# Optimization experiments

Measured on AMD Instinct MI355X. Metric: run time of the kernel, lower is better.

## Reference

```python
"""Hybrid streaming-encoder trunk: DEPTH interleaved layers, final RMSNorm.

Layer i (token mixer = i mod 2: 0 -> short gated conv, 1 -> multi-scale pooling):
  x += 1/2 * SwiGLU(RMSNorm(x))                      (macaron half-step FFN #1)
  h  = RMSNorm(x); z = h @ W_in   (one combined projection, columns split into
       mixer channels | 4-head memory cross-attention queries)
  x += concat([mixer(z_mix), memxattn(z_q, RMSNorm(mem))]) @ W_out
  x += 1/2 * SwiGLU(RMSNorm(x))                      (macaron half-step FFN #2)
Output: RMSNorm(x).
Inputs: x (BATCH, SEQ, D_MODEL) f32, mem (BATCH, N_MEM, D_MODEL) f32, weights.
Output: (BATCH, SEQ, D_MODEL).
All sequence mixing is causal per frame (hence chunk-causal for CHUNK=64).
"""
import jax, jax.numpy as jnp
from jax import lax

D_MODEL = 1024
BATCH = 4
SEQ = 8192
DEPTH = 2

N_MIXERS = 2
N_MEM = 256
XATTN_HEADS = 4
XATTN_HEAD_DIM = 64
XATTN_WIDTH = XATTN_HEADS * XATTN_HEAD_DIM
MIX_WIDTH = D_MODEL - XATTN_WIDTH
CONV_WIDTH = 3
POOL_WINDOWS = (2, 4, 8, 16)
POOL_GROUPS = len(POOL_WINDOWS)
POOL_GROUP_DIM = MIX_WIDTH // POOL_GROUPS
D_FF = 2816
RMS_EPS = 1e-6
N_LAYERS_A = (DEPTH + 1) // 2
N_LAYERS_B = DEPTH // 2


def rms_norm(x, g):
    xf = x.astype(jnp.float32)
    y = xf * lax.rsqrt(jnp.mean(xf * xf, axis=-1, keepdims=True) + RMS_EPS)
    return (y * g.astype(jnp.float32)).astype(x.dtype)


def swiglu(h, w_gu, w_down):
    g, u = jnp.split(h @ w_gu, 2, axis=-1)
    return (jax.nn.silu(g) * u) @ w_down


def causal_short_conv(u, w):
    s = u.shape[1]
    up = jnp.pad(u, ((0, 0), (CONV_WIDTH - 1, 0), (0, 0)))
    y = w[0] * up[:, 0:s]
    for k in range(1, CONV_WIDTH):
        y = y + w[k] * up[:, k:k + s]
    return y


def multiscale_pool(p, w_group, scale):
    s = p.shape[1]
    pos = jnp.arange(s, dtype=jnp.float32)[None, :, None]
    outs = []
    for gi, win in enumerate(POOL_WINDOWS):
        pg = p[..., gi * POOL_GROUP_DIM:(gi + 1) * POOL_GROUP_DIM]
        pf = pg.astype(jnp.float32)
        csum = jnp.cumsum(pf, axis=1)
        cfull = jnp.pad(csum, ((0, 0), (1, 0), (0, 0)))
        lower = jnp.pad(cfull[:, :s - win + 1], ((0, 0), (win - 1, 0), (0, 0)))
        count = jnp.minimum(pos + 1.0, float(win))
        mean = (csum - lower) / count
        outs.append(((mean - pf).astype(p.dtype)) @ w_group[gi])
    return jnp.concatenate(outs, axis=-1) * scale


def mem_cross_attn(q, mem_h, w_kv):
    b, s, _ = q.shape
    k, v = jnp.split(mem_h @ w_kv, 2, axis=-1)
    qh = q.reshape(b, s, XATTN_HEADS, XATTN_HEAD_DIM)
    kh = k.reshape(b, N_MEM, XATTN_HEADS, XATTN_HEAD_DIM)
    vh = v.reshape(b, N_MEM, XATTN_HEADS, XATTN_HEAD_DIM)
    scores = jnp.einsum('bshd,bmhd->bhsm', qh, kh).astype(jnp.float32) * (XATTN_HEAD_DIM ** -0.5)
    probs = jax.nn.softmax(scores, axis=-1).astype(q.dtype)
    out = jnp.einsum('bhsm,bmhd->bshd', probs, vh)
    return out.reshape(b, s, XATTN_WIDTH)


def setup_inputs(seed: int = 0) -> dict:
    key = jax.random.key(seed)
    ks = jax.random.split(key, 24)
    f32 = jnp.float32

    def nrm(k, shape, scale):
        return jax.random.normal(k, shape, f32) * scale

    def gain(k, shape):
        return 1.0 + 0.05 * jax.random.normal(k, shape, f32)

    return {
        "x": jax.random.normal(ks[0], (BATCH, SEQ, D_MODEL), f32),
        "mem": jax.random.normal(ks[1], (BATCH, N_MEM, D_MODEL), f32),
        "ffn1_norm": gain(ks[2], (DEPTH, D_MODEL)),
        "ffn1_w_gu": nrm(ks[3], (DEPTH, D_MODEL, 2 * D_FF), D_MODEL ** -0.5),
        "ffn1_w_down": nrm(ks[4], (DEPTH, D_FF, D_MODEL), D_FF ** -0.5),
        "mix_norm": gain(ks[5], (DEPTH, D_MODEL)),
        "mem_norm": gain(ks[6], (DEPTH, D_MODEL)),
        "w_kv": nrm(ks[7], (DEPTH, D_MODEL, 2 * XATTN_WIDTH), D_MODEL ** -0.5),
        "w_out": nrm(ks[8], (DEPTH, D_MODEL, D_MODEL), D_MODEL ** -0.5),
        "conv_w_in": nrm(ks[9], (N_LAYERS_A, D_MODEL, 3 * MIX_WIDTH + XATTN_WIDTH), D_MODEL ** -0.5),
        "conv_w": nrm(ks[10], (N_LAYERS_A, CONV_WIDTH, MIX_WIDTH), CONV_WIDTH ** -0.5),
        "pool_w_in": nrm(ks[11], (N_LAYERS_B, D_MODEL, MIX_WIDTH + XATTN_WIDTH), D_MODEL ** -0.5),
        "pool_w_group": nrm(ks[12], (N_LAYERS_B, POOL_GROUPS, POOL_GROUP_DIM, POOL_GROUP_DIM), POOL_GROUP_DIM ** -0.5),
        "pool_scale": 1.0 + 0.1 * jax.random.normal(ks[13], (N_LAYERS_B, MIX_WIDTH), f32),
        "ffn2_norm": gain(ks[14], (DEPTH, D_MODEL)),
        "ffn2_w_gu": nrm(ks[15], (DEPTH, D_MODEL, 2 * D_FF), D_MODEL ** -0.5),
        "ffn2_w_down": nrm(ks[16], (DEPTH, D_FF, D_MODEL), D_FF ** -0.5),
        "final_norm": gain(ks[17], (D_MODEL,)),
    }


def reference(x, mem, ffn1_norm, ffn1_w_gu, ffn1_w_down, mix_norm, mem_norm, w_kv, w_out,
              conv_w_in, conv_w, pool_w_in, pool_w_group, pool_scale,
              ffn2_norm, ffn2_w_gu, ffn2_w_down, final_norm):
    ia = 0
    ib = 0
    for i in range(DEPTH):
        x = x + 0.5 * swiglu(rms_norm(x, ffn1_norm[i]), ffn1_w_gu[i], ffn1_w_down[i])
        h = rms_norm(x, mix_norm[i])
        mem_h = rms_norm(mem, mem_norm[i])
        if i % N_MIXERS == 0:
            z = h @ conv_w_in[ia]
            gate_b = z[..., :MIX_WIDTH]
            gate_c = z[..., MIX_WIDTH:2 * MIX_WIDTH]
            val = z[..., 2 * MIX_WIDTH:3 * MIX_WIDTH]
            q = z[..., 3 * MIX_WIDTH:]
            mix = gate_b * causal_short_conv(gate_c * val, conv_w[ia])
            ia += 1
        else:
            z = h @ pool_w_in[ib]
            mix = multiscale_pool(z[..., :MIX_WIDTH], pool_w_group[ib], pool_scale[ib])
            q = z[..., MIX_WIDTH:]
            ib += 1
        att = mem_cross_attn(q, mem_h, w_kv[i])
        x = x + jnp.concatenate([mix, att], axis=-1) @ w_out[i]
        x = x + 0.5 * swiglu(rms_norm(x, ffn2_norm[i]), ffn2_w_gu[i], ffn2_w_down[i])
    return rms_norm(x, final_norm)
```

## Files before the change

kernel.hip:

```cpp
#include <hip/hip_runtime.h>
#include <hip/hip_cooperative_groups.h>
#include <cstdio>
#include <cstdint>
namespace cg = cooperative_groups;
#ifndef PROBE
#define PROBE 0
#endif
#ifndef K_ALIGN
#define K_ALIGN true
#endif
#ifndef RELAX_EPI
#define RELAX_EPI false
#endif
#ifndef USE_PRE
#define USE_PRE true
#endif
#ifndef K_SP2_RESID
#define K_SP2_RESID K_SP2
#endif
#ifndef PG8_WGM
#define PG8_WGM 8
#endif
#ifndef K_SP2
#define K_SP2 true
// ... 12 lines not shown
__host__ __device__ __forceinline__ void stage_rc(int b, int& R, int& C) { const int st = b / 1024, sb = b % 1024, swz = sb ^ (((sb >> 9) & 1) << 5); R = (st >> 1) * 16 + swz / 64; C = (st & 1) * 32 + (swz % 64) / 2; }
__host__ __device__ __forceinline__ int perm32(int rho) { const int n = rho >> 4, i = rho & 15; return 8 * (i >> 2) + 4 * n + (i & 3); }

struct Unit { int pm, pn; };
struct Gemm { const bf16_t* A; const bf16_t* Bt; int M, N, K; };

struct StaticOrder {
    int nM, nN, nwg, G, c;
    __host__ __device__ void init(int M, int N, int G_, int c_) { nM = M / BM; nN = N / BM; nwg = nM * nN; G = G_; c = c_; }
    __host__ __device__ bool next(int i, Unit& u) const {
        const long L = (long)i * G + c; if (L >= nwg) return false;
        int wgid = (int)L; { const int q = nwg / NXCD, r = nwg % NXCD, xcd = wgid % NXCD, off = wgid / NXCD; wgid = (xcd < r ? xcd * (q + 1) : r * (q + 1) + (xcd - r) * q) + off; }
        const int nig = WGM * nN, gid = wgid / nig, fm = gid * WGM, gsz = (nM - fm) < WGM ? (nM - fm) : WGM;
        u.pm = fm + ((wgid % nig) % gsz); u.pn = (wgid % nig) / gsz; return true;
    }
    __device__ __forceinline__ void a_ready(const Unit&) const {}
    __device__ __forceinline__ void done(const Unit&) const {}
};

__device__ __forceinline__ unsigned cvt_pk_bf16(float lo, float hi) { unsigned r; asm volatile("v_cvt_pk_bf16_f32 %0, %1, %2" : "=v"(r) : "v"(lo), "v"(hi)); return r; }
typedef float f32x2 __attribute__((ext_vector_type(2)));
constexpr float RMS_EPS = 1e-6f;
constexpr float SSQ_FX = 1024.0f;
__device__ __forceinline__ float rstd_from_bits(unsigned bits) { return __builtin_amdgcn_rsqf((float)bits * (1.0f / (1024.0f * SSQ_FX)) + RMS_EPS); }
__device__ __forceinline__ float rstd_of(const float* ssq, int row) { return rstd_from_bits(((const unsigned*)ssq)[row]); }

template <bool OUT8, bool IN8 = false> struct EpiSwigluT {
    static constexpr bool FP8 = IN8, PERM = true, AFTER_DRAIN = false, PRE = USE_PRE; static constexpr int NST = 8;
    bf16_t* O; const float* ssq; int ldo;
    __device__ __forceinline__ void operator()(const f32x4 (&acc)[2][2][4][2], const Unit& u, int wr, int wc, int fr, int fq, const PG8_LAS float* rs) const {
        const int row0 = u.pm * BM + wr * 64 + fr, col0 = u.pn * HALF + wc * 32 + 8 * fq;
        float rr[2][4];
#pragma unroll
        for (int ai = 0; ai < 2; ++ai)
#pragma unroll
            for (int m = 0; m < 4; ++m) rr[ai][m] = USE_PRE ? rs[wr * 64 + fr + ai * HALF + m * 16] : rstd_of(ssq, row0 + ai * HALF + m * 16);
#pragma unroll
        for (int ai = 0; ai < 2; ++ai)
#pragma unroll
            for (int m = 0; m < 4; ++m) {
                const int row = row0 + ai * HALF + m * 16;
                const float r = IN8 ? rr[ai][m] * (1.0f / 32.0f) : rr[ai][m];
                const float k1 = -1.4426950408889634f * r, r2 = r * r;
                unsigned w[4]; f32x2 hh[2][2];
#pragma unroll
                for (int n = 0; n < 2; ++n)
#pragma unroll
// ... 123 lines not shown
                        u32x4 w; w.x = cvt_pk_bf16(v0[0], v0[1]); w.y = cvt_pk_bf16(v0[2], v0[3]); w.z = cvt_pk_bf16(v1[0], v1[1]); w.w = cvt_pk_bf16(v1[2], v1[3]);
                        *(u32x4*)(O + (size_t)(row0 + ai * HALF + m * 16) * 1792 + col0 + bj * HALF) = w; } }
        }
    }
};
struct EpiNull {
    static constexpr bool FP8 = false, PERM = true, AFTER_DRAIN = false, PRE = false; static constexpr int NST = 0;
    float* sink;
    __device__ __forceinline__ void operator()(const f32x4 (&acc)[2][2][4][2], const Unit& u, int wr, int wc, int fr, int fq, const PG8_LAS float*) const {
        float t = 0.f;
#pragma unroll
        for (int ai = 0; ai < 2; ++ai)
#pragma unroll
            for (int bj = 0; bj < 2; ++bj)
#pragma unroll
                for (int m = 0; m < 4; ++m)
#pragma unroll
                    for (int n = 0; n < 2; ++n) t += (acc[ai][bj][m][n][0] + acc[ai][bj][m][n][1]) + (acc[ai][bj][m][n][2] + acc[ai][bj][m][n][3]);
        if (t == 123456.78125f) sink[u.pm * 256 + fr] = t;
    }
};
typedef EpiSwigluT<false> EpiSwiglu; typedef EpiSwigluT<true> EpiSwiglu8; typedef EpiSwigluT<true, true> EpiSwiglu88; typedef EpiSwigluT<false, true> EpiSwiglu08; typedef EpiResidT<false> EpiResid; typedef EpiResidT<true> EpiResid8;
template <class Epi, class Sched, bool ALIGN_EPI = false, bool SP2 = false>
__device__ __forceinline__ void gemm_phase(PG8_LAS unsigned char* lds, PG8_LAS float* rs, const Gemm g, const Sched& S, const Epi& E) {
    int tid = threadIdx.x; asm volatile("" : "+v"(tid));
    const int wid = __builtin_amdgcn_readfirstlane(tid >> 6), lane = tid & 63, wr = wid >> 2, wc = wid & 3, fr = lane & 15, fq = lane >> 4;
    const int K = g.K, nt = K / BK;
    unsigned voffA, voffB;
    { int R, C; stage_rc(tid * 16, R, C); const int Rb = Epi::PERM ? ((R & ~31) + perm32(R & 31)) : R;
        voffA = (unsigned)(R * K + C) * 2u; voffB = (unsigned)(Rb * K + C) * 2u; }
    const size_t qstep = (size_t)64 * K * 2;
    const size_t kstep = (size_t)(BK * 2);
    const size_t hstep = (size_t)HALF * K * 2;
    const size_t tstep = 2 * hstep;
    const unsigned ldsw = (unsigned)wid * 1024u;
    const int aoff = lds_byte(wr * 64 + fr, fq * 8), boff = lds_byte(wc * 32 + fr, fq * 8);
#define PG8_SA(b, h) (((b) * 2 + (h)) * HTB)
#define PG8_SB(b, h) ((4 + (b) * 2 + (h)) * HTB)
#define PG8_STAGE(bufoff, gbase, voff) do { _Pragma("unroll") for (int _i = 0; _i < 2; ++_i) \
        __builtin_amdgcn_global_load_lds((const unsigned*)((const char*)(gbase) + _i * qstep + (voff)), (PG8_LAS unsigned*)(lds + (bufoff) + ldsw + _i * 8192), 16, 0, 0); } while (0)
#define PG8_LDA(dst, b, h) do { _Pragma("unroll") for (int m = 0; m < 4; ++m) _Pragma("unroll") for (int k = 0; k < 2; ++k) dst[m][k] = *(const PG8_LAS bf16x8*)(lds + PG8_SA(b, h) + aoff + m * 2048 + k * 1024); } while (0)
#define PG8_LDB(dst, b, h) do { _Pragma("unroll") for (int n = 0; n < 2; ++n) _Pragma("unroll") for (int k = 0; k < 2; ++k) dst[n][k] = *(const PG8_LAS bf16x8*)(lds + PG8_SB(b, h) + boff + n * 2048 + k * 1024); } while (0)
#define PG8_CAT8(x, y) __builtin_shufflevector(__builtin_bit_cast(v4i_t, (x)), __builtin_bit_cast(v4i_t, (y)), 0, 1, 2, 3, 4, 5, 6, 7)
#define PG8_MMA(ai, bj, At, Bt) do { __builtin_amdgcn_s_setprio(1); \
        if constexpr (Epi::FP8) {   \
            _Pragma("unroll") for (int m = 0; m < 4; ++m) _Pragma("unroll") for (int n = 0; n < 2; ++n) \
                asm volatile("v_mfma_scale_f32_16x16x128_f8f6f4 %0, %1, %2, %0, %3, %3 op_sel_hi:[0,0,0]" : "+v"(acc[ai][bj][m][n]) : "v"(PG8_CAT8(Bt[n][0], Bt[n][1])), "v"(PG8_CAT8(At[m][0], At[m][1])), "v"(sc8));   \
        } else { \
            _Pragma("unroll") for (int m = 0; m < 4; ++m) _Pragma("unroll") for (int n = 0; n < 2; ++n) _Pragma("unroll") for (int k = 0; k < 2; ++k) \
                acc[ai][bj][m][n] = __builtin_amdgcn_mfma_f32_16x16x32_bf16(Bt[n][k], At[m][k], acc[ai][bj][m][n], 0, 0, 0); } \
        __builtin_amdgcn_s_setprio(0); } while (0)
#define PG8_WAIT_V(n) asm volatile("s_waitcnt vmcnt(" #n ")" ::: "memory")
#define PG8_WAIT_VN(N) asm volatile("s_waitcnt vmcnt(%0)" :: "n"(N) : "memory")
#define PG8_WAIT_L(n) asm volatile("s_waitcnt lgkmcnt(" #n ")" ::: "memory")
#define PG8_BAR __builtin_amdgcn_s_barrier()
#define PG8_SCHED __builtin_amdgcn_sched_barrier(0)
    Unit cur, nxt; int ui = 0;
    if (!S.next(0, cur)) return;
    f32x4 acc[2][2][4][2];
#pragma unroll
    for (int a = 0; a < 2; ++a)
#pragma unroll
        for (int b = 0; b < 2; ++b)
#pragma unroll
            for (int m = 0; m < 4; ++m)
#pragma unroll
                for (int n = 0; n < 2; ++n) acc[a][b][m][n] = (f32x4){0.f, 0.f, 0.f, 0.f};
    bf16x8 At[4][2], B0[2][2], B1[2][2];
    const unsigned sc8 = 0x7f7f7f7fu; (void)sc8;
    const char* cA = (const char*)g.A + (size_t)cur.pm * tstep; const char* cB = (const char*)g.Bt + (size_t)cur.pn * tstep;
    S.a_ready(cur);
    float pre = 1.0f;
#define PG8_PRELOAD(u) do { if constexpr (Epi::PRE) { if (E.ssq) { const float* _p = E.ssq + (u).pm * BM + (tid & (BM - 1)); asm volatile("global_load_dword %0, %1, off" : "=v"(pre) : "v"(_p) : "memory"); } } } while (0)
    PG8_PRELOAD(cur);
    if constexpr (SP2) {
        PG8_STAGE(PG8_SB(0, 0), cB, voffB); PG8_STAGE(PG8_SB(0, 1), cB + hstep, voffB); PG8_STAGE(PG8_SA(0, 0), cA, voffA); PG8_STAGE(PG8_SA(0, 1), cA + hstep, voffA);
        if (wr == 1) PG8_BAR;
        PG8_WAIT_V(2); PG8_BAR;
        PG8_STAGE(PG8_SB(1, 0), cB + kstep, voffB); PG8_STAGE(PG8_SA(1, 0), cA + kstep, voffA); PG8_STAGE(PG8_SB(1, 1), cB + hstep + kstep, voffB);
        PG8_WAIT_V(6); PG8_BAR;
    } else {
        PG8_STAGE(PG8_SB(0, 0), cB, voffB); PG8_STAGE(PG8_SA(0, 0), cA, voffA); PG8_STAGE(PG8_SB(0, 1), cB + hstep, voffB); PG8_STAGE(PG8_SA(0, 1), cA + hstep, voffA);
        if (wr == 1) PG8_BAR;
        PG8_WAIT_V(4); PG8_BAR;
        PG8_STAGE(PG8_SB(1, 0), cB + kstep, voffB); PG8_STAGE(PG8_SA(1, 0), cA + kstep, voffA); PG8_STAGE(PG8_SB(1, 1), cB + hstep + kstep, voffB);
        PG8_WAIT_V(6); PG8_BAR;
    }
    for (;;) {
        const bool has_next = S.next(ui + 1, nxt);
        const char* nA = has_next ? (const char*)g.A + (size_t)nxt.pm * tstep : cA; const char* nB = has_next ? (const char*)g.Bt + (size_t)nxt.pn * tstep : cB;
        for (int t = 0; t < nt; t += 2) {
            const bool last = (t == nt - 2);
// ... 50 lines not shown
        if constexpr (ALIGN_EPI) { if (wr == 1) PG8_BAR; }
    }
    PG8_WAIT_V(0);
    if constexpr (!ALIGN_EPI) { if (wr == 0) PG8_BAR; }
    PG8_BAR;
    if constexpr (Epi::AFTER_DRAIN) { E.fused(acc, cur, wr, wc, fr, fq, lds, wid, lane); S.done(cur); }
#undef PG8_PRELOAD
#undef PG8_SA
#undef PG8_SB
#undef PG8_STAGE
#undef PG8_LDA
#undef PG8_LDB
#undef PG8_MMA
#undef PG8_CAT8
#undef PG8_WAIT_V
#undef PG8_WAIT_L
#undef PG8_WAIT_VN
#undef PG8_BAR
#undef PG8_SCHED
}
}
constexpr int NWAVES = 8;
#ifndef F8MASK
#define F8MASK 8
#endif
constexpr int F8_DOWN = F8MASK;
#ifndef F8GU
#define F8GU 8
#endif
constexpr int F8_GU = F8GU;
constexpr float GU8_SCALE = 32.0f;
__device__ __forceinline__ bool f8_gu(int idx) { return ((F8_GU >> idx) & 1) != 0; }
constexpr float W8_SCALE = 64.0f;
__device__ __forceinline__ bool f8_down(int idx) { return F8_DOWN == 15 ? true : (F8_DOWN == 0 ? false : ((F8_DOWN >> idx) & 1) != 0); }
constexpr int NB = 4, SEQ = 8192, D = 1024, FF = 2816, M = NB * SEQ, NMEM = 256, MW = 768, XW = 256, MROWS = NB * NMEM;
constexpr int NWIN0 = 3 * MW + XW, NWIN1 = MW + XW, PG = 192, LDZ0 = 2 * MW + XW;
constexpr size_t MiB = 1u << 20;
constexpr size_t WS_SSQ = 0;
constexpr size_t WS_BAR = 896 * 1024, BAR_ZERO_BYTES = 16 * 1024;
constexpr size_t WS_KB = 1 * MiB;
constexpr size_t WS_VT = 2 * MiB;
constexpr size_t WS_MEMN = 3 * MiB;
constexpr size_t WS_WGU = 8 * MiB, SZ_WGU = 11 * MiB;
constexpr size_t WS_WD = 52 * MiB, SZ_WD = (size_t)D * FF * 2;
constexpr size_t WS_WOUT = 74 * MiB, SZ_WOUT = 2 * MiB;
constexpr size_t WS_WKV = 78 * MiB, SZ_WKV = 1 * MiB;
constexpr size_t WS_WIN0 = 80 * MiB, WS_WIN1 = 85 * MiB;
constexpr size_t WS_XB = 88 * MiB;
constexpr size_t WS_CAT = 152 * MiB;
constexpr size_t WS_ACT = 216 * MiB;
constexpr size_t WS_XB8 = 392 * MiB;
constexpr size_t WS_END = 424 * MiB;
static_assert(WS_WD + 4 * SZ_WD <= WS_WOUT && WS_WIN0 + (size_t)NWIN0 * D * 2 <= WS_WIN1 && WS_WIN1 + 2 * MiB <= WS_XB, "ws map");
constexpr int MISC_OFF = 131072, RS_OFF = 131072 + 256, LDS_BYTES = 131072 + 256 + 1024;

#define GAS __attribute__((address_space(1)))
#define LAS __attribute__((address_space(3)))
typedef unsigned short bf16;
typedef unsigned v4u __attribute__((ext_vector_type(4)));
typedef unsigned v2u __attribute__((ext_vector_type(2)));
typedef float f32x4 __attribute__((ext_vector_type(4)));
typedef short bf16x8 __attribute__((ext_vector_type(8)));
#define LDS_WAIT() asm volatile("s_waitcnt lgkmcnt(0)" ::: "memory")
__device__ __forceinline__ unsigned pk2(float lo, float hi) { return pg8::cvt_pk_bf16(lo, hi); }
__device__ __forceinline__ float bflo(unsigned p) { return __uint_as_float(p << 16); }
__device__ __forceinline__ float bfhi(unsigned p) { return __uint_as_float(p & 0xffff0000u); }
__device__ __forceinline__ float wave_sum(float v) {
#pragma unroll
    for (int o = 1; o < 64; o <<= 1) v += __shfl_xor(v, o);
    return v;
}
#define XB_TMO      128
#define XB_XCNT(j)  (256  + 64 * (j))
#define XB_XSUB(j)  (1280 + 64 * (j))
#define XB_XGEN(j)  (2304 + 64 * (j))
#define XB_TOP      3328
#define XB_TOPGEN   3392
#define XCD_BAR_WORDS 3456
#define XB_SPIN_CAP (1u << 18)

__device__ __forceinline__ unsigned xb_ld(unsigned* p)              { return __hip_atomic_load(p, __ATOMIC_RELAXED, __HIP_MEMORY_SCOPE_AGENT); }
__device__ __forceinline__ unsigned xb_add(unsigned* p, unsigned v) { return __hip_atomic_fetch_add(p, v, __ATOMIC_RELAXED, __HIP_MEMORY_SCOPE_AGENT); }
__device__ __forceinline__ unsigned xb_xcc_id() { return (unsigned)__builtin_amdgcn_s_getreg((3 << 11) | 20) & 0xFu; }
#define XB_SPIN(cond, bar) do { unsigned _sp = 0; while (cond) { __builtin_amdgcn_s_sleep(1); \
    if ((++_sp & 255u) == 0u) { if (xb_ld(&(bar)[XB_TMO])) break; if (_sp > XB_SPIN_CAP) { atomicAdd(&(bar)[XB_TMO], 1u); break; } } } } while (0)

struct XcdBarrier {
    unsigned* bar; unsigned x;
    volatile LAS unsigned* st;
};

__device__ __forceinline__ XcdBarrier xcd_barrier_post(unsigned* bar, volatile LAS unsigned* st) {
    XcdBarrier b; b.bar = bar; b.x = xb_xcc_id(); b.st = st;
    if (threadIdx.x == 0) (void)xb_add(&bar[XB_XCNT(b.x)], 1u);
    return b;
}
__device__ __forceinline__ void xcd_barrier_complete(unsigned* bar, unsigned x, unsigned& nloc, unsigned& nx) {
    const unsigned G = gridDim.x * gridDim.y * gridDim.z;
    unsigned sum, cnt, mine, sp = 0u;
    for (;;) {
        sum = 0u; cnt = 0u; mine = 0u;
#pragma unroll
        for (unsigned j = 0; j < 16; ++j) { const unsigned c = xb_ld(&bar[XB_XCNT(j)]); sum += c; cnt += (c > 0u) ? 1u : 0u; mine = (j == x) ? c : mine; }
        if (sum == G) break;
        __builtin_amdgcn_s_sleep(1);
        if ((++sp & 255u) == 0u) { if (xb_ld(&bar[XB_TMO])) break; if (sp > XB_SPIN_CAP) { atomicAdd(&bar[XB_TMO], 1u); break; } }
    }
    nloc = mine > 0u ? mine : 1u; nx = cnt > 0u ? cnt : 1u;
}

__device__ __forceinline__ void xcd_barrier(const XcdBarrier& b) {
    asm volatile("s_waitcnt vmcnt(0)" ::: "memory");
    __syncthreads();
    if (threadIdx.x == 0) {
        unsigned* bar = b.bar;
        __builtin_amdgcn_s_waitcnt(0);
        unsigned nloc = b.st[0], nx = b.st[1];
        if (nloc == 0u) { xcd_barrier_complete(bar, b.x, nloc, nx); b.st[0] = nloc; b.st[1] = nx; }
        const unsigned old = xb_add(&bar[XB_XSUB(b.x)], 1u);
        const unsigned gen = old / nloc;
        if (old + 1u == (gen + 1u) * nloc) {
            __builtin_amdgcn_fence(__ATOMIC_RELEASE, "agent");
            asm volatile("s_waitcnt vmcnt(0)" ::: "memory");
            const unsigned og = xb_add(&bar[XB_TOP], 1u);
            const unsigned tg = og / nx;
            if (og + 1u == (tg + 1u) * nx) xb_add(&bar[XB_TOPGEN], 1u);
            else XB_SPIN(xb_ld(&bar[XB_TOPGEN]) == tg, bar);
            __builtin_amdgcn_fence(__ATOMIC_ACQUIRE, "agent");
            xb_add(&bar[XB_XGEN(b.x)], 1u);
            asm volatile("s_waitcnt vmcnt(0)" ::: "memory");
        } else {
            XB_SPIN(xb_ld(&bar[XB_XGEN(b.x)]) == gen, bar);
            __builtin_amdgcn_fence(__ATOMIC_ACQUIRE, "agent");
            asm volatile("s_waitcnt vmcnt(0)" ::: "memory");
        }
    }
    __syncthreads();
// ... 142 lines not shown
#pragma unroll
        for (int c = 0; c < 4; ++c) o[c] = (f32x4){0.f, 0.f, 0.f, 0.f};
#pragma unroll
        for (int t = 0; t < 8; ++t) {
            const v4u pw = (v4u){pk2(s[2 * t][0], s[2 * t][1]), pk2(s[2 * t][2], s[2 * t][3]), pk2(s[2 * t + 1][0], s[2 * t + 1][1]), pk2(s[2 * t + 1][2], s[2 * t + 1][3])};
            const bf16x8 pb = __builtin_bit_cast(bf16x8, pw);
#pragma unroll
            for (int c = 0; c < 4; ++c) {
                const LAS unsigned char* vp = lds + VOFF + (16 * c + fr) * VROW + (32 * t + 4 * fq) * 2;
                const v2u lo = *(const LAS v2u*)vp, hi = *(const LAS v2u*)(vp + 32);
                const bf16x8 va = __builtin_bit_cast(bf16x8, (v4u){lo.x, lo.y, hi.x, hi.y});
                o[c] = __builtin_amdgcn_mfma_f32_16x16x32_bf16(va, pb, o[c], 0, 0, 0);
            }
        }
        const float inv = 1.0f / sum;
        bf16* op = cat + row * D + MW + h * 64 + 4 * fq;
#pragma unroll
        for (int c = 0; c < 4; ++c) *(v2u*)(op + 16 * c) = (v2u){pk2(o[c][0] * inv, o[c][1] * inv), pk2(o[c][2] * inv, o[c][3] * inv)};
    }
    __syncthreads();
}

#define UNPACK8(p, f) do { f[0] = bflo((p).x); f[1] = bfhi((p).x); f[2] = bflo((p).y); f[3] = bfhi((p).y); f[4] = bflo((p).z); f[5] = bfhi((p).z); f[6] = bflo((p).w); f[7] = bfhi((p).w); } while (0)
__device__ __forceinline__ void conv_mix(const bf16* z, const float* cw, bf16* cat, int gtid, int NGT) {
    for (int idx = gtid; idx < M * (MW / 8); idx += NGT) {
        const int row = idx / (MW / 8), c = idx % (MW / 8), t = row & (SEQ - 1);
        const bf16* zp = z + (size_t)row * LDZ0 + c * 8;
        const v4u pb = *(const v4u*)zp;
        v4u pu[3]; f32x4 w0[3], w1[3];
#pragma unroll
        for (int k = 0; k < 3; ++k) {
            const int dt = 2 - k, back = (t >= dt) ? dt : 0;
            pu[k] = *(const v4u*)(zp - (size_t)back * LDZ0 + MW);
            w0[k] = *(const f32x4*)(cw + k * MW + c * 8); w1[k] = *(const f32x4*)(cw + k * MW + c * 8 + 4);
        }
        float y[8], gb[8]; UNPACK8(pb, gb);
#pragma unroll
        for (int e = 0; e < 8; ++e) y[e] = 0.f;
#pragma unroll
        for (int k = 0; k < 3; ++k) {
            const float mk = (t >= 2 - k) ? 1.0f : 0.0f;
            float uu[8]; UNPACK8(pu[k], uu);
            const f32x4 a0 = w0[k] * mk, a1 = w1[k] * mk;
            y[0] += a0.x * uu[0]; y[1] += a0.y * uu[1]; y[2] += a0.z * uu[2]; y[3] += a0.w * uu[3];
            y[4] += a1.x * uu[4]; y[5] += a1.y * uu[5]; y[6] += a1.z * uu[6]; y[7] += a1.w * uu[7];
        }
        *(v4u*)(cat + (size_t)row * D + c * 8) = (v4u){pk2(gb[0] * y[0], gb[1] * y[1]), pk2(gb[2] * y[2], gb[3] * y[3]), pk2(gb[4] * y[4], gb[5] * y[5]), pk2(gb[6] * y[6], gb[7] * y[7])};
    }
}
template <int W> __device__ __forceinline__ void pool_item(const bf16* zp, int t, bf16* outp) {
    v4u p[W];
#pragma unroll
    for (int i = 0; i < W; ++i) { const int back = (i <= t) ? i : 0; p[i] = *(const v4u*)(zp - (size_t)back * NWIN1); }
    float a[8], p0[8]; UNPACK8(p[0], p0);
#pragma unroll
    for (int e = 0; e < 8; ++e) a[e] = p0[e];
#pragma unroll
    for (int i = 1; i < W; ++i) { float f[8]; UNPACK8(p[i], f); const float mk = (i <= t) ? 1.0f : 0.0f;
#pragma unroll
        for (int e = 0; e < 8; ++e) a[e] += f[e] * mk; }
    const int cnt = (t + 1) < W ? (t + 1) : W; const float ic = 1.0f / (float)cnt;
    *(v4u*)outp = (v4u){pk2(a[0] * ic - p0[0], a[1] * ic - p0[1]), pk2(a[2] * ic - p0[2], a[3] * ic - p0[3]), pk2(a[4] * ic - p0[4], a[5] * ic - p0[5]), pk2(a[6] * ic - p0[6], a[7] * ic - p0[7])};
}
__device__ __forceinline__ void pool_mix(const bf16* z, bf16* cat, int gtid, int NGT) {
    for (int idx = gtid; idx < M * (MW / 8); idx += NGT) {
        const int blk = idx / 192, rem = idx % 192, g = __builtin_amdgcn_readfirstlane(blk / (M / 8)), rb = blk % (M / 8);
        const int row = rb * 8 + rem / 24, c = g * 24 + rem % 24, t = row & (SEQ - 1);
        const bf16* zp = z + (size_t)row * NWIN1 + c * 8; bf16* op = cat + (size_t)row * D + c * 8;
        if (g == 0) pool_item<2>(zp, t, op); else if (g == 1) pool_item<4>(zp, t, op); else if (g == 2) pool_item<8>(zp, t, op); else pool_item<16>(zp, t, op);
    }
}

__global__ void __launch_bounds__(NWAVES * 64, 2) fwd_megakernel(Args a) {
    extern __shared__ __attribute__((aligned(16))) unsigned char lds_raw[];
    LAS unsigned char* lds = (LAS unsigned char*)lds_raw;
    cg::grid_group grid = cg::this_grid();
    const int G = gridDim.x, bx = blockIdx.x;
#define TID_VIEW() int tid = threadIdx.x; asm volatile("" : "+v"(tid)); const int lane = tid & 63, wave = __builtin_amdgcn_readfirstlane(tid >> 6); \
    const int gw = bx * NWAVES + wave, NGW = G * NWAVES, gtid = bx * (NWAVES * 64) + tid, NGT = G * NWAVES * 64; (void)lane; (void)gw; (void)NGW; (void)gtid; (void)NGT;
    unsigned char* ws = a.ws;
    float* ssq = (float*)(ws + WS_SSQ);
    bf16* XB = (bf16*)(ws + WS_XB); bf16* CAT = (bf16*)(ws + WS_CAT); bf16* ACT = (bf16*)(ws + WS_ACT); bf16* Z = ACT;

    if (threadIdx.x < 64) ((LAS unsigned*)(lds + MISC_OFF))[threadIdx.x] = 0u;
    __syncthreads();
    const XcdBarrier bar = xcd_barrier_post((unsigned*)(ws + WS_BAR), (volatile LAS unsigned*)(lds + MISC_OFF));
    grid.sync();
    for (int rep = 0; rep < ((PROBE & 1) ? 2 : 1); ++rep) { TID_VIEW(); prologue(a, lds, gw, NGW, wave, lane, gtid, NGT); }
    xcd_barrier(bar);

#pragma unroll 1
    for (int i = 0; i < 4; ++i) {
        const int l = i >> 1, isv = i & 1;
        const bf16* memn = (const bf16*)(ws + WS_MEMN) + (size_t)l * MROWS * D; const bf16* wkv = (const bf16*)(ws + WS_WKV + l * SZ_WKV);
        pg8::Gemm g{isv ? wkv + (size_t)256 * D : memn, isv ? memn : wkv, isv ? 256 : MROWS, isv ? MROWS : 256, D};
        pg8::StaticOrder S; S.init(g.M, g.N, G, (bx + G - 4 * i) % G);
        pg8::EpiBf16S E{isv ? (bf16*)(ws + WS_VT) + (size_t)l * 256 * MROWS : (bf16*)(ws + WS_KB) + (size_t)l * MROWS * 256, isv ? MROWS : 256, nullptr};
        pg8::gemm_phase<pg8::EpiBf16S, pg8::StaticOrder, K_ALIGN, K_SP2>(lds, (LAS float*)(lds + RS_OFF), g, S, E);
    }

#pragma unroll 1
    for (int step = 0; step < 14; ++step) {
        const int l = step / 7, s = step % 7;
        if (s == 0 || s == 5) {
            const int f = (s == 5) ? 1 : 0;
            pg8::Gemm g{XB, (const bf16*)(ws + WS_WGU + (2 * l + f) * SZ_WGU), M, 2 * FF, D};
            pg8::StaticOrder S; S.init(M, 2 * FF, G, bx);
            static_assert((F8_GU & ~F8_DOWN) == 0 && (F8_GU & 5) == 0, "an FP8 gate|up projection is only wired for FFN 2 (its e4m3 input copy comes from the W_out epilogue) and together with an FP8 down projection");
            if (f8_gu(2 * l + f)) {
                pg8::Gemm g8{(const bf16*)(ws + WS_XB8), g.Bt, M, 2 * FF, D / 2};
                pg8::EpiSwiglu88 E{ACT, ssq + (size_t)(3 * l + 2 * f) * M, FF};
                pg8::gemm_phase<pg8::EpiSwiglu88, pg8::StaticOrder, K_ALIGN, K_SP2>(lds, (LAS float*)(lds + RS_OFF), g8, S, E);
            } else if (f8_down(2 * l + f)) { pg8::EpiSwiglu8 E{ACT, ssq + (size_t)(3 * l + 2 * f) * M, FF};
                pg8::gemm_phase<pg8::EpiSwiglu8, pg8::StaticOrder, K_ALIGN, K_SP2>(lds, (LAS float*)(lds + RS_OFF), g, S, E);
            } else { pg8::EpiSwiglu E{ACT, ssq + (size_t)(3 * l + 2 * f) * M, FF};
                pg8::gemm_phase<pg8::EpiSwiglu, pg8::StaticOrder, K_ALIGN, K_SP2>(lds, (LAS float*)(lds + RS_OFF), g, S, E); }
#if (PROBE & 512)
            { struct FixedOrder : pg8::StaticOrder { __device__ bool next(int i, pg8::Unit& u) const { const long L = (long)i * G + c; if (L >= nwg) return false; u.pm = c % 8; u.pn = (c / 8) % 4; return true; } };
              FixedOrder SF; SF.init(M, 2 * FF, G, bx); pg8::EpiNull EN{(float*)(ws + 7 * MiB)}; pg8::gemm_phase<pg8::EpiNull, FixedOrder, K_ALIGN, K_SP2>(lds, (LAS float*)(lds + RS_OFF), g, SF, EN); }
#endif
#if (PROBE & 256)
            { pg8::EpiNull EN{(float*)(ws + 7 * MiB)}; pg8::gemm_phase<pg8::EpiNull, pg8::StaticOrder, K_ALIGN, K_SP2>(lds, (LAS float*)(lds + RS_OFF), g, S, EN); }
#endif
        } else if (s == 1 || s == 4 || s == 6) {
            const int f = (s == 6) ? 1 : 0; const bool isout = (s == 4);
            pg8::Gemm g{isout ? CAT : ACT, isout ? (const bf16*)(ws + WS_WOUT + l * SZ_WOUT) : (const bf16*)(ws + WS_WD + (2 * l + f) * SZ_WD), M, D, isout ? D : FF};
            pg8::StaticOrder S; S.init(M, D, G, bx);
#if (PROBE & 24)
            if (((PROBE & 8) && !isout) || ((PROBE & 16) && isout)) {
                pg8::EpiResid E0{(step == 1) ? a.in[0] : nullptr, isout ? ACT : CAT, (float*)(ws + 7 * MiB), isout ? 1.0f : 0.5f};
                pg8::gemm_phase<pg8::EpiResid, pg8::StaticOrder, K_ALIGN, K_SP2_RESID>(lds, (LAS float*)(lds + RS_OFF), g, S, E0); }
#endif
            if (!isout && f8_down(2 * l + f)) {
                pg8::Gemm g8{ACT, g.Bt, M, D, FF / 2};
                pg8::EpiResid8 E{(step == 1) ? a.in[0] : nullptr, XB, ssq + (size_t)(3 * l + 1 + 2 * f) * M, 0.5f / W8_SCALE};
                pg8::gemm_phase<pg8::EpiResid8, pg8::StaticOrder, K_ALIGN, K_SP2_RESID>(lds, (LAS float*)(lds + RS_OFF), g8, S, E);
            } else {
            if (isout && f8_gu(2 * l + 1)) {
                typedef pg8::EpiResidT<false, (long)(WS_XB8 - WS_XB)> EpiResidX8;
                EpiResidX8 E{nullptr, XB, ssq + (size_t)(3 * l + 2) * M, 1.0f};
                pg8::gemm_phase<EpiResidX8, pg8::StaticOrder, K_ALIGN, K_SP2_RESID>(lds, (LAS float*)(lds + RS_OFF), g, S, E);
            } else {
            pg8::EpiResid E{(step == 1) ? a.in[0] : nullptr, XB, ssq + (size_t)(3 * l + (isout ? 2 : 1 + 2 * f)) * M, isout ? 1.0f : 0.5f};
            pg8::gemm_phase<pg8::EpiResid, pg8::StaticOrder, K_ALIGN, K_SP2_RESID>(lds, (LAS float*)(lds + RS_OFF), g, S, E); } }
        } else if (s == 2) {
            const int N = l ? NWIN1 : NWIN0;
            pg8::Gemm g{XB, (const bf16*)(ws + (l ? WS_WIN1 : WS_WIN0)), M, N, D};
            pg8::StaticOrder S; S.init(M, N, G, bx);
            if (l == 0) { pg8::EpiWin0 E{Z, ssq + (size_t)(3 * l + 1) * M};
                pg8::gemm_phase<pg8::EpiWin0, pg8::StaticOrder, K_ALIGN, K_SP2>(lds, (LAS float*)(lds + RS_OFF), g, S, E);
            } else { pg8::EpiBf16S E{Z, N, ssq + (size_t)(3 * l + 1) * M};
                pg8::gemm_phase<pg8::EpiBf16S, pg8::StaticOrder, K_ALIGN, K_SP2>(lds, (LAS float*)(lds + RS_OFF), g, S, E); }
        } else {
            for (int rep = 0; rep < ((PROBE & 4) ? 2 : 1); ++rep) {
            TID_VIEW();
            const int ldz = l ? NWIN1 : LDZ0, qoff = l ? MW : 2 * MW;
            const bf16* Kb = (const bf16*)(ws + WS_KB) + (size_t)l * MROWS * 256; const bf16* Vt = (const bf16*)(ws + WS_VT) + (size_t)l * 256 * MROWS;
            for (int u = bx; u < NB * 4 * (SEQ / 512); u += G) { const int rp = u % (SEQ / 512), bh = u / (SEQ / 512);
                attn_unit(lds, Z, ldz, qoff, Kb, Vt, CAT, bh >> 2, bh & 3, 2 * rp, tid, lane, wave); }
            if (l == 0) conv_mix(Z, a.in[10], CAT, gtid, NGT); else pool_mix(Z, CAT, gtid, NGT);
            }
        }
        xcd_barrier(bar);
        if (PROBE & 64) xcd_barrier(bar);
    }
    for (int rep = 0; rep < ((PROBE & 128) ? 2 : 1); ++rep) { TID_VIEW(); const float* sq = ssq + (size_t)6 * M; const f32x4* gr = (const f32x4*)a.in[17] + lane * 2;
      const f32x4 g0 = gr[0], g1 = gr[1], g2 = gr[128], g3 = gr[129];
      for (int m0 = gw; m0 < M; m0 += 4 * NGW) {
        v4u p[4][2];
#pragma unroll
        for (int q = 0; q < 4; ++q) { const int m = m0 + q * NGW; const v4u* xr = (const v4u*)(XB + (size_t)(m < M ? m : m0) * D) + lane; p[q][0] = xr[0]; p[q][1] = xr[64]; }
#pragma unroll
        for (int q = 0; q < 4; ++q) { const int m = m0 + q * NGW; if (m < M) { const float r = pg8::rstd_of(sq, m); f32x4* orow = (f32x4*)(a.out + (size_t)m * D) + lane * 2;
            float f[8]; UNPACK8(p[q][0], f);
            orow[0] = (f32x4){f[0] * r * g0.x, f[1] * r * g0.y, f[2] * r * g0.z, f[3] * r * g0.w}; orow[1] = (f32x4){f[4] * r * g1.x, f[5] * r * g1.y, f[6] * r * g1.z, f[7] * r * g1.w};
            UNPACK8(p[q][1], f);
            orow[128] = (f32x4){f[0] * r * g2.x, f[1] * r * g2.y, f[2] * r * g2.z, f[3] * r * g2.w}; orow[129] = (f32x4){f[4] * r * g3.x, f[5] * r * g3.y, f[6] * r * g3.z, f[7] * r * g3.w}; } }
      } }
}

extern "C" void kernel_launch(void* const* d_in, const int* in_sizes, int n_in, void* d_out, int out_size, void* d_ws, size_t ws_size, hipStream_t stream) {
    static int grid = 0;
    if (grid == 0) {
        if (n_in != 18 || in_sizes[0] != M * D || out_size != M * D || ws_size < WS_END) { fprintf(stderr, "kernel_launch: unexpected shapes (n_in %d, in0 %d, out %d, ws %zu)\n", n_in, n_in > 0 ? in_sizes[0] : -1, out_size, ws_size); grid = -1; return; }
        int dev = 0, cus = 0, per_cu = 0;
        if (hipGetDevice(&dev) != hipSuccess || hipDeviceGetAttribute(&cus, hipDeviceAttributeMultiprocessorCount, dev) != hipSuccess) { grid = -1; return; }
        if (hipFuncSetAttribute((const void*)fwd_megakernel, hipFuncAttributeMaxDynamicSharedMemorySize, LDS_BYTES) != hipSuccess) { fprintf(stderr, "kernel_launch: hipFuncSetAttribute failed\n"); grid = -1; return; }
// ... 14 lines not shown
```

Baseline: 2.288 ms.

## Dynamically schedule mixer chunks via atomic counter and overlap with attention

Replaces the static grid-stride conv/pool mixer loop with atomically claimed chunks, letting odd blocks process a share of mixer work before their attention units and all blocks drain the rest afterward, to balance load between attention and mixer phases. It also enables FP8 for an additional down projection (F8MASK 8->12) and rewrites thread-id derivation from wave index plus mbcnt with opaque asm barriers. This adds atomic traffic and extra block syncs per chunk and slightly changes numerics. The counter in workspace must be reset between calls.

```diff
diff --git a/kernel.hip b/kernel.hip
--- a/kernel.hip
+++ b/kernel.hip
@@ -58,7 +58,8 @@
 typedef float f32x2 __attribute__((ext_vector_type(2)));
 constexpr float RMS_EPS = 1e-6f;
 constexpr float SSQ_FX = 1024.0f;
-__device__ __forceinline__ float rstd_from_bits(unsigned bits) { return __builtin_amdgcn_rsqf((float)bits * (1.0f / (1024.0f * SSQ_FX)) + RMS_EPS); }
+__device__ __forceinline__ float rstd_from_bits(unsigned bits) { float eps = RMS_EPS; asm volatile("" : "+v"(eps));
+    return __builtin_amdgcn_rsqf((float)bits * (1.0f / (1024.0f * SSQ_FX)) + eps); }
 __device__ __forceinline__ float rstd_of(const float* ssq, int row) { return rstd_from_bits(((const unsigned*)ssq)[row]); }
 
 template <bool OUT8, bool IN8 = false> struct EpiSwigluT {
@@ -228,8 +229,9 @@
 };
 typedef EpiSwigluT<false> EpiSwiglu; typedef EpiSwigluT<true> EpiSwiglu8; typedef EpiSwigluT<true, true> EpiSwiglu88; typedef EpiSwigluT<false, true> EpiSwiglu08; typedef EpiResidT<false> EpiResid; typedef EpiResidT<true> EpiResid8;
 template <class Epi, class Sched, bool ALIGN_EPI = false, bool SP2 = false>
-__device__ __forceinline__ void gemm_phase(PG8_LAS unsigned char* lds, PG8_LAS float* rs, const Gemm g, const Sched& S, const Epi& E) {
-    int tid = threadIdx.x; asm volatile("" : "+v"(tid));
+__device__ __forceinline__ void gemm_phase(PG8_LAS unsigned char* lds, PG8_LAS float* rs, int wave0, const Gemm g, const Sched& S, const Epi& E) {
+    unsigned z0_ = 0u; asm volatile("" : "+v"(z0_));
+    const int tid = wave0 * 64 + (int)__builtin_amdgcn_mbcnt_hi(~0u, __builtin_amdgcn_mbcnt_lo(~0u, z0_));
     const int wid = __builtin_amdgcn_readfirstlane(tid >> 6), lane = tid & 63, wr = wid >> 2, wc = wid & 3, fr = lane & 15, fq = lane >> 4;
     const int K = g.K, nt = K / BK;
     unsigned voffA, voffB;
@@ -273,7 +275,7 @@
 #pragma unroll
                 for (int n = 0; n < 2; ++n) acc[a][b][m][n] = (f32x4){0.f, 0.f, 0.f, 0.f};
     bf16x8 At[4][2], B0[2][2], B1[2][2];
-    const unsigned sc8 = 0x7f7f7f7fu; (void)sc8;
+    unsigned sc8 = 0x7f7f7f7fu; asm volatile("" : "+v"(sc8)); (void)sc8;
     const char* cA = (const char*)g.A + (size_t)cur.pm * tstep; const char* cB = (const char*)g.Bt + (size_t)cur.pn * tstep;
     S.a_ready(cur);
     float pre = 1.0f;
@@ -370,9 +372,12 @@
 }
 constexpr int NWAVES = 8;
 #ifndef F8MASK
-#define F8MASK 8
+#define F8MASK 12
 #endif
 constexpr int F8_DOWN = F8MASK;
+#ifndef MIX_SPLIT
+#define MIX_SPLIT 35
+#endif
 #ifndef F8GU
 #define F8GU 8
 #endif
@@ -418,6 +423,7 @@
     for (int o = 1; o < 64; o <<= 1) v += __shfl_xor(v, o);
     return v;
 }
+__device__ __forceinline__ int tid_from_wave(int wave0) { unsigned z_ = 0u; asm volatile("" : "+v"(z_)); return wave0 * 64 + (int)__builtin_amdgcn_mbcnt_hi(~0u, __builtin_amdgcn_mbcnt_lo(~0u, z_)); }
 #define XB_TMO      128
 #define XB_XCNT(j)  (256  + 64 * (j))
 #define XB_XSUB(j)  (1280 + 64 * (j))
@@ -438,9 +444,9 @@
     volatile LAS unsigned* st;
 };
 
-__device__ __forceinline__ XcdBarrier xcd_barrier_post(unsigned* bar, volatile LAS unsigned* st) {
+__device__ __forceinline__ XcdBarrier xcd_barrier_post(unsigned* bar, volatile LAS unsigned* st, int tid) {
     XcdBarrier b; b.bar = bar; b.x = xb_xcc_id(); b.st = st;
-    if (threadIdx.x == 0) (void)xb_add(&bar[XB_XCNT(b.x)], 1u);
+    if (tid == 0) (void)xb_add(&bar[XB_XCNT(b.x)], 1u);
     return b;
 }
 __device__ __forceinline__ void xcd_barrier_complete(unsigned* bar, unsigned x, unsigned& nloc, unsigned& nx) {
@@ -457,10 +463,11 @@
     nloc = mine > 0u ? mine : 1u; nx = cnt > 0u ? cnt : 1u;
 }
 
-__device__ __forceinline__ void xcd_barrier(const XcdBarrier& b) {
+__device__ __forceinline__ void xcd_barrier(const XcdBarrier& b, int wave0) {
+    const int tid = tid_from_wave(wave0);
     asm volatile("s_waitcnt vmcnt(0)" ::: "memory");
     __syncthreads();
-    if (threadIdx.x == 0) {
+    if (tid == 0) {
         unsigned* bar = b.bar;
         __builtin_amdgcn_s_waitcnt(0);
         unsigned nloc = b.st[0], nx = b.st[1];
@@ -649,8 +656,8 @@
 }
 
 #define UNPACK8(p, f) do { f[0] = bflo((p).x); f[1] = bfhi((p).x); f[2] = bflo((p).y); f[3] = bfhi((p).y); f[4] = bflo((p).z); f[5] = bfhi((p).z); f[6] = bflo((p).w); f[7] = bfhi((p).w); } while (0)
-__device__ __forceinline__ void conv_mix(const bf16* z, const float* cw, bf16* cat, int gtid, int NGT) {
-    for (int idx = gtid; idx < M * (MW / 8); idx += NGT) {
+__device__ __forceinline__ void conv_mix(const bf16* z, const float* cw, bf16* cat, int gtid, int NGT, int last = M * (MW / 8)) {
+    for (int idx = gtid; idx < last; idx += NGT) {
         const int row = idx / (MW / 8), c = idx % (MW / 8), t = row & (SEQ - 1);
         const bf16* zp = z + (size_t)row * LDZ0 + c * 8;
         const v4u pb = *(const v4u*)zp;
@@ -689,8 +696,8 @@
     const int cnt = (t + 1) < W ? (t + 1) : W; const float ic = 1.0f / (float)cnt;
     *(v4u*)outp = (v4u){pk2(a[0] * ic - p0[0], a[1] * ic - p0[1]), pk2(a[2] * ic - p0[2], a[3] * ic - p0[3]), pk2(a[4] * ic - p0[4], a[5] * ic - p0[5]), pk2(a[6] * ic - p0[6], a[7] * ic - p0[7])};
 }
-__device__ __forceinline__ void pool_mix(const bf16* z, bf16* cat, int gtid, int NGT) {
-    for (int idx = gtid; idx < M * (MW / 8); idx += NGT) {
+__device__ __forceinline__ void pool_mix(const bf16* z, bf16* cat, int gtid, int NGT, int last = M * (MW / 8)) {
+    for (int idx = gtid; idx < last; idx += NGT) {
         const int blk = idx / 192, rem = idx % 192, g = __builtin_amdgcn_readfirstlane(blk / (M / 8)), rb = blk % (M / 8);
         const int row = rb * 8 + rem / 24, c = g * 24 + rem % 24, t = row & (SEQ - 1);
         const bf16* zp = z + (size_t)row * NWIN1 + c * 8; bf16* op = cat + (size_t)row * D + c * 8;
@@ -703,18 +710,19 @@
     LAS unsigned char* lds = (LAS unsigned char*)lds_raw;
     cg::grid_group grid = cg::this_grid();
     const int G = gridDim.x, bx = blockIdx.x;
-#define TID_VIEW() int tid = threadIdx.x; asm volatile("" : "+v"(tid)); const int lane = tid & 63, wave = __builtin_amdgcn_readfirstlane(tid >> 6); \
+#define TID_VIEW() int tid = tid_from_wave(wave0); const int lane = tid & 63, wave = __builtin_amdgcn_readfirstlane(tid >> 6); \
     const int gw = bx * NWAVES + wave, NGW = G * NWAVES, gtid = bx * (NWAVES * 64) + tid, NGT = G * NWAVES * 64; (void)lane; (void)gw; (void)NGW; (void)gtid; (void)NGT;
     unsigned char* ws = a.ws;
     float* ssq = (float*)(ws + WS_SSQ);
     bf16* XB = (bf16*)(ws + WS_XB); bf16* CAT = (bf16*)(ws + WS_CAT); bf16* ACT = (bf16*)(ws + WS_ACT); bf16* Z = ACT;
 
-    if (threadIdx.x < 64) ((LAS unsigned*)(lds + MISC_OFF))[threadIdx.x] = 0u;
+    const int wave0 = __builtin_amdgcn_readfirstlane((int)threadIdx.x >> 6);
+    if (wave0 == 0) ((LAS unsigned*)(lds + MISC_OFF))[tid_from_wave(0)] = 0u;
     __syncthreads();
-    const XcdBarrier bar = xcd_barrier_post((unsigned*)(ws + WS_BAR), (volatile LAS unsigned*)(lds + MISC_OFF));
+    const XcdBarrier bar = xcd_barrier_post((unsigned*)(ws + WS_BAR), (volatile LAS unsigned*)(lds + MISC_OFF), tid_from_wave(wave0));
     grid.sync();
     for (int rep = 0; rep < ((PROBE & 1) ? 2 : 1); ++rep) { TID_VIEW(); prologue(a, lds, gw, NGW, wave, lane, gtid, NGT); }
-    xcd_barrier(bar);
+    xcd_barrier(bar, wave0);
 
 #pragma unroll 1
     for (int i = 0; i < 4; ++i) {
@@ -723,7 +731,7 @@
         pg8::Gemm g{isv ? wkv + (size_t)256 * D : memn, isv ? memn : wkv, isv ? 256 : MROWS, isv ? MROWS : 256, D};
         pg8::StaticOrder S; S.init(g.M, g.N, G, (bx + G - 4 * i) % G);
         pg8::EpiBf16S E{isv ? (bf16*)(ws + WS_VT) + (size_t)l * 256 * MROWS : (bf16*)(ws + WS_KB) + (size_t)l * MROWS * 256, isv ? MROWS : 256, nullptr};
-        pg8::gemm_phase<pg8::EpiBf16S, pg8::StaticOrder, K_ALIGN, K_SP2>(lds, (LAS float*)(lds + RS_OFF), g, S, E);
+        pg8::gemm_phase<pg8::EpiBf16S, pg8::StaticOrder, K_ALIGN, K_SP2>(lds, (LAS float*)(lds + RS_OFF), wave0, g, S, E);
     }
 
 #pragma unroll 1
@@ -737,17 +745,17 @@
             if (f8_gu(2 * l + f)) {
                 pg8::Gemm g8{(const bf16*)(ws + WS_XB8), g.Bt, M, 2 * FF, D / 2};
                 pg8::EpiSwiglu88 E{ACT, ssq + (size_t)(3 * l + 2 * f) * M, FF};
-                pg8::gemm_phase<pg8::EpiSwiglu88, pg8::StaticOrder, K_ALIGN, K_SP2>(lds, (LAS float*)(lds + RS_OFF), g8, S, E);
+                pg8::gemm_phase<pg8::EpiSwiglu88, pg8::StaticOrder, K_ALIGN, K_SP2>(lds, (LAS float*)(lds + RS_OFF), wave0, g8, S, E);
             } else if (f8_down(2 * l + f)) { pg8::EpiSwiglu8 E{ACT, ssq + (size_t)(3 * l + 2 * f) * M, FF};
-                pg8::gemm_phase<pg8::EpiSwiglu8, pg8::StaticOrder, K_ALIGN, K_SP2>(lds, (LAS float*)(lds + RS_OFF), g, S, E);
+                pg8::gemm_phase<pg8::EpiSwiglu8, pg8::StaticOrder, K_ALIGN, K_SP2>(lds, (LAS float*)(lds + RS_OFF), wave0, g, S, E);
             } else { pg8::EpiSwiglu E{ACT, ssq + (size_t)(3 * l + 2 * f) * M, FF};
-                pg8::gemm_phase<pg8::EpiSwiglu, pg8::StaticOrder, K_ALIGN, K_SP2>(lds, (LAS float*)(lds + RS_OFF), g, S, E); }
+                pg8::gemm_phase<pg8::EpiSwiglu, pg8::StaticOrder, K_ALIGN, K_SP2>(lds, (LAS float*)(lds + RS_OFF), wave0, g, S, E); }
 #if (PROBE & 512)
             { struct FixedOrder : pg8::StaticOrder { __device__ bool next(int i, pg8::Unit& u) const { const long L = (long)i * G + c; if (L >= nwg) return false; u.pm = c % 8; u.pn = (c / 8) % 4; return true; } };
-              FixedOrder SF; SF.init(M, 2 * FF, G, bx); pg8::EpiNull EN{(float*)(ws + 7 * MiB)}; pg8::gemm_phase<pg8::EpiNull, FixedOrder, K_ALIGN, K_SP2>(lds, (LAS float*)(lds + RS_OFF), g, SF, EN); }
+              FixedOrder SF; SF.init(M, 2 * FF, G, bx); pg8::EpiNull EN{(float*)(ws + 7 * MiB)}; pg8::gemm_phase<pg8::EpiNull, FixedOrder, K_ALIGN, K_SP2>(lds, (LAS float*)(lds + RS_OFF), wave0, g, SF, EN); }
 #endif
 #if (PROBE & 256)
-            { pg8::EpiNull EN{(float*)(ws + 7 * MiB)}; pg8::gemm_phase<pg8::EpiNull, pg8::StaticOrder, K_ALIGN, K_SP2>(lds, (LAS float*)(lds + RS_OFF), g, S, EN); }
+            { pg8::EpiNull EN{(float*)(ws + 7 * MiB)}; pg8::gemm_phase<pg8::EpiNull, pg8::StaticOrder, K_ALIGN, K_SP2>(lds, (LAS float*)(lds + RS_OFF), wave0, g, S, EN); }
 #endif
         } else if (s == 1 || s == 4 || s == 6) {
             const int f = (s == 6) ? 1 : 0; const bool isout = (s == 4);
@@ -756,40 +764,47 @@
 #if (PROBE & 24)
             if (((PROBE & 8) && !isout) || ((PROBE & 16) && isout)) {
                 pg8::EpiResid E0{(step == 1) ? a.in[0] : nullptr, isout ? ACT : CAT, (float*)(ws + 7 * MiB), isout ? 1.0f : 0.5f};
-                pg8::gemm_phase<pg8::EpiResid, pg8::StaticOrder, K_ALIGN, K_SP2_RESID>(lds, (LAS float*)(lds + RS_OFF), g, S, E0); }
+                pg8::gemm_phase<pg8::EpiResid, pg8::StaticOrder, K_ALIGN, K_SP2_RESID>(lds, (LAS float*)(lds + RS_OFF), wave0, g, S, E0); }
 #endif
             if (!isout && f8_down(2 * l + f)) {
                 pg8::Gemm g8{ACT, g.Bt, M, D, FF / 2};
                 pg8::EpiResid8 E{(step == 1) ? a.in[0] : nullptr, XB, ssq + (size_t)(3 * l + 1 + 2 * f) * M, 0.5f / W8_SCALE};
-                pg8::gemm_phase<pg8::EpiResid8, pg8::StaticOrder, K_ALIGN, K_SP2_RESID>(lds, (LAS float*)(lds + RS_OFF), g8, S, E);
+                pg8::gemm_phase<pg8::EpiResid8, pg8::StaticOrder, K_ALIGN, K_SP2_RESID>(lds, (LAS float*)(lds + RS_OFF), wave0, g8, S, E);
             } else {
             if (isout && f8_gu(2 * l + 1)) {
                 typedef pg8::EpiResidT<false, (long)(WS_XB8 - WS_XB)> EpiResidX8;
                 EpiResidX8 E{nullptr, XB, ssq + (size_t)(3 * l + 2) * M, 1.0f};
-                pg8::gemm_phase<EpiResidX8, pg8::StaticOrder, K_ALIGN, K_SP2_RESID>(lds, (LAS float*)(lds + RS_OFF), g, S, E);
+                pg8::gemm_phase<EpiResidX8, pg8::StaticOrder, K_ALIGN, K_SP2_RESID>(lds, (LAS float*)(lds + RS_OFF), wave0, g, S, E);
             } else {
             pg8::EpiResid E{(step == 1) ? a.in[0] : nullptr, XB, ssq + (size_t)(3 * l + (isout ? 2 : 1 + 2 * f)) * M, isout ? 1.0f : 0.5f};
-            pg8::gemm_phase<pg8::EpiResid, pg8::StaticOrder, K_ALIGN, K_SP2_RESID>(lds, (LAS float*)(lds + RS_OFF), g, S, E); } }
+            pg8::gemm_phase<pg8::EpiResid, pg8::StaticOrder, K_ALIGN, K_SP2_RESID>(lds, (LAS float*)(lds + RS_OFF), wave0, g, S, E); } }
         } else if (s == 2) {
             const int N = l ? NWIN1 : NWIN0;
             pg8::Gemm g{XB, (const bf16*)(ws + (l ? WS_WIN1 : WS_WIN0)), M, N, D};
             pg8::StaticOrder S; S.init(M, N, G, bx);
             if (l == 0) { pg8::EpiWin0 E{Z, ssq + (size_t)(3 * l + 1) * M};
-                pg8::gemm_phase<pg8::EpiWin0, pg8::StaticOrder, K_ALIGN, K_SP2>(lds, (LAS float*)(lds + RS_OFF), g, S, E);
+                pg8::gemm_phase<pg8::EpiWin0, pg8::StaticOrder, K_ALIGN, K_SP2>(lds, (LAS float*)(lds + RS_OFF), wave0, g, S, E);
             } else { pg8::EpiBf16S E{Z, N, ssq + (size_t)(3 * l + 1) * M};
-                pg8::gemm_phase<pg8::EpiBf16S, pg8::StaticOrder, K_ALIGN, K_SP2>(lds, (LAS float*)(lds + RS_OFF), g, S, E); }
+                pg8::gemm_phase<pg8::EpiBf16S, pg8::StaticOrder, K_ALIGN, K_SP2>(lds, (LAS float*)(lds + RS_OFF), wave0, g, S, E); }
         } else {
             for (int rep = 0; rep < ((PROBE & 4) ? 2 : 1); ++rep) {
             TID_VIEW();
             const int ldz = l ? NWIN1 : LDZ0, qoff = l ? MW : 2 * MW;
             const bf16* Kb = (const bf16*)(ws + WS_KB) + (size_t)l * MROWS * 256; const bf16* Vt = (const bf16*)(ws + WS_VT) + (size_t)l * 256 * MROWS;
+            unsigned* ctr = (unsigned*)(ws + WS_BAR) + 4000 + 64 * l;
+            volatile LAS unsigned* bc = (volatile LAS unsigned*)(lds + MISC_OFF + 64);
+            constexpr int CHK = 4096, NCHK = M * (MW / 8) / CHK;
+#define MIX_CHUNKS(limit) for (;;) { if (tid == 0) { unsigned one_ = 1u; asm volatile("" : "+v"(one_)); *bc = __hip_atomic_fetch_add(ctr, one_, __ATOMIC_RELAXED, __HIP_MEMORY_SCOPE_AGENT); } __syncthreads(); const int c_ = (int)*bc; __syncthreads(); \
+                if (c_ >= NCHK) break; if (l == 0) conv_mix(Z, a.in[10], CAT, c_ * CHK + tid, NWAVES * 64, (c_ + 1) * CHK); else pool_mix(Z, CAT, c_ * CHK + tid, NWAVES * 64, (c_ + 1) * CHK); if (c_ >= (limit)) break; }
+            if (bx & 1) { MIX_CHUNKS(MIX_SPLIT * NCHK / 100) }
             for (int u = bx; u < NB * 4 * (SEQ / 512); u += G) { const int rp = u % (SEQ / 512), bh = u / (SEQ / 512);
                 attn_unit(lds, Z, ldz, qoff, Kb, Vt, CAT, bh >> 2, bh & 3, 2 * rp, tid, lane, wave); }
-            if (l == 0) conv_mix(Z, a.in[10], CAT, gtid, NGT); else pool_mix(Z, CAT, gtid, NGT);
+            MIX_CHUNKS(NCHK)
+#undef MIX_CHUNKS
             }
         }
-        xcd_barrier(bar);
-        if (PROBE & 64) xcd_barrier(bar);
+        xcd_barrier(bar, wave0);
+        if (PROBE & 64) xcd_barrier(bar, wave0);
     }
     for (int rep = 0; rep < ((PROBE & 128) ? 2 : 1); ++rep) { TID_VIEW(); const float* sq = ssq + (size_t)6 * M; const f32x4* gr = (const f32x4*)a.in[17] + lane * 2;
       const f32x4 g0 = gr[0], g1 = gr[1], g2 = gr[128], g3 = gr[129];
```

Measured after the change: 2.210 ms. -3.4%, faster.
